# Kernel optimization log

Measured on AMD Instinct MI355X. Metric: run time of the kernel, lower is better.

The kernel has to match this reference:

```python
"""Hybrid chunk-causal streaming encoder trunk, DEPTH layers, final RMSNorm.

Input  x: (BATCH, SEQ, D_MODEL) float32.  Output: (BATCH, SEQ, D_MODEL).
Even layers: parallel head groups of multi-head latent attention (MLA, low-rank
q / kv compression + decoupled rotary key, block-causal chunk mask) and
stick-breaking attention (no softmax, no positions, strictly causal), sharing one
combined input projection and one output projection (outputs concatenated).
Odd layers: chunked band attention (own chunk + 8 previous chunks) with a learned
per-head bias indexed by clipped relative distance.
Every layer: pre-RMSNorm -> mixer -> residual add, pre-RMSNorm -> SwiGLU -> residual add.
"""
import functools
import jax, jax.numpy as jnp
from jax import lax

D_MODEL = 1024
BATCH = 8
SEQ = 2048
DEPTH = 2

CHUNK = 64
Q_BLOCK = 128
MLA_HEADS = 8
MLA_NOPE = 64
MLA_ROPE = 32
MLA_V = 64
Q_LORA = 384
KV_LORA = 256
ROPE_THETA = 10000.0
SB_HEADS = 8
SB_DIM = 64
C_HEADS = 16
C_DIM = 64
LEFT_CHUNKS = 8
BAND = (LEFT_CHUNKS + 1) * CHUNK
REL_CLIP = 256
D_FF = -(-8 * D_MODEL // (3 * 256)) * 256
EVEN_IN = Q_LORA + KV_LORA + MLA_ROPE + 3 * SB_HEADS * SB_DIM
MIX_EVEN = MLA_HEADS * MLA_V + SB_HEADS * SB_DIM
MIX_ODD = C_HEADS * C_DIM
N_EVEN = (DEPTH + 1) // 2
N_ODD = DEPTH // 2
RMS_EPS = 1e-6


def rms_norm(x, g):
    x32 = x.astype(jnp.float32)
    y = x32 * lax.rsqrt(jnp.mean(x32 * x32, axis=-1, keepdims=True) + RMS_EPS)
    return (y * g.astype(jnp.float32)).astype(x.dtype)


def rope_tables(seq, dim):
    pos = jnp.arange(seq, dtype=jnp.float32)
    inv_freq = ROPE_THETA ** (-jnp.arange(0, dim, 2, dtype=jnp.float32) / dim)
    ang = pos[:, None] * inv_freq[None, :]
    return jnp.cos(ang), jnp.sin(ang)


def apply_rope(x, cos, sin):
    half = x.shape[-1] // 2
    c, s = cos.astype(x.dtype), sin.astype(x.dtype)
    x1, x2 = x[..., :half], x[..., half:]
    return jnp.concatenate([x1 * c - x2 * s, x2 * c + x1 * s], axis=-1)


def swiglu(u, w_gate, w_up, w_down):
    return (jax.nn.silu(u @ w_gate) * (u @ w_up)) @ w_down


def mla_stick_breaking_mixer(u, w_in, g_cq, w_uq, g_ckv, w_ukv, w_out):
    """Parallel head groups: MLA (8 heads) | stick-breaking (8 heads). u: (B,S,D)."""
    bsz, seq, _ = u.shape
    proj = u @ w_in
    o1 = Q_LORA
    o2 = o1 + KV_LORA
    o3 = o2 + MLA_ROPE
    nb = SB_HEADS * SB_DIM
    c_q, c_kv, k_r = proj[..., :o1], proj[..., o1:o2], proj[..., o2:o3]
    q_b = proj[..., o3:o3 + nb].reshape(bsz, seq, SB_HEADS, SB_DIM)
    k_b = proj[..., o3 + nb:o3 + 2 * nb].reshape(bsz, seq, SB_HEADS, SB_DIM)
    v_b = proj[..., o3 + 2 * nb:].reshape(bsz, seq, SB_HEADS, SB_DIM)

    cos, sin = rope_tables(seq, MLA_ROPE)
    q_a = (rms_norm(c_q, g_cq) @ w_uq).reshape(bsz, seq, MLA_HEADS, MLA_NOPE + MLA_ROPE)
    q_a = jnp.concatenate([q_a[..., :MLA_NOPE],
                           apply_rope(q_a[..., MLA_NOPE:], cos[:, None, :], sin[:, None, :])], axis=-1)
    kv = (rms_norm(c_kv, g_ckv) @ w_ukv).reshape(bsz, seq, MLA_HEADS, MLA_NOPE + MLA_V)
    k_rope = apply_rope(k_r, cos, sin)
    k_a = jnp.concatenate([kv[..., :MLA_NOPE],
                           jnp.broadcast_to(k_rope[:, :, None, :], (bsz, seq, MLA_HEADS, MLA_ROPE))], axis=-1)
    v_a = kv[..., MLA_NOPE:]
    scale_a = (MLA_NOPE + MLA_ROPE) ** -0.5
    scale_b = SB_DIM ** -0.5

    outs_a, outs_b = [], []
    for blk in range(seq // Q_BLOCK):
        t0 = blk * Q_BLOCK
        kend = t0 + Q_BLOCK
        t_pos = t0 + jnp.arange(Q_BLOCK)[:, None]
        s_pos = jnp.arange(kend)[None, :]
        s_a = jnp.einsum('bqhd,bkhd->bhqk', q_a[:, t0:kend], k_a[:, :kend]).astype(jnp.float32) * scale_a
        chunk_ok = (s_pos // CHUNK) <= (t_pos // CHUNK)
        p_a = jax.nn.softmax(jnp.where(chunk_ok, s_a, -jnp.inf), axis=-1)
        outs_a.append(jnp.einsum('bhqk,bkhd->bqhd', p_a.astype(v_a.dtype), v_a[:, :kend]))
        z = jnp.einsum('bqhd,bkhd->bhqk', q_b[:, t0:kend], k_b[:, :kend]).astype(jnp.float32) * scale_b
        before = s_pos < t_pos
        log_keep = jnp.where(before, jax.nn.log_sigmoid(-z), 0.0)
        log_between = lax.cumsum(log_keep, axis=3, reverse=True) - log_keep
        w_b = jnp.where(before, jnp.exp(jax.nn.log_sigmoid(z) + log_between), 0.0)
        outs_b.append(jnp.einsum('bhqk,bkhd->bqhd', w_b.astype(v_b.dtype), v_b[:, :kend]))

    o_a = jnp.concatenate(outs_a, axis=1).reshape(bsz, seq, MLA_HEADS * MLA_V)
    o_b = jnp.concatenate(outs_b, axis=1).reshape(bsz, seq, SB_HEADS * SB_DIM)
    return jnp.concatenate([o_a, o_b], axis=-1) @ w_out


def chunk_band_mixer(u, w_qkv, rel_bias, w_out):
    """Each chunk attends to itself and the previous LEFT_CHUNKS chunks. u: (B,S,D)."""
    bsz, seq, _ = u.shape
    n_chunks = seq // CHUNK
    qkv = (u @ w_qkv).reshape(bsz, n_chunks, CHUNK, 3, C_HEADS, C_DIM)
    q, k, v = qkv[:, :, :, 0], qkv[:, :, :, 1], qkv[:, :, :, 2]
    pad = ((0, 0), (LEFT_CHUNKS, 0), (0, 0), (0, 0), (0, 0))
    k_p = jnp.pad(k, pad)
    v_p = jnp.pad(v, pad)
    scores = jnp.concatenate(
        [jnp.einsum('bnqhd,bnkhd->bnhqk', q, k_p[:, i:i + n_chunks]) for i in range(LEFT_CHUNKS + 1)],
        axis=-1).astype(jnp.float32) * (C_DIM ** -0.5)
    q_in = jnp.arange(CHUNK)[:, None]
    j = jnp.arange(BAND)[None, :]
    rel = (LEFT_CHUNKS - j // CHUNK) * CHUNK + q_in - j % CHUNK
    bias = rel_bias[:, jnp.clip(rel, -REL_CLIP, REL_CLIP) + REL_CLIP]
    valid = (jnp.arange(n_chunks)[:, None] - LEFT_CHUNKS + j // CHUNK) >= 0
    scores = scores + bias.astype(jnp.float32)[None, None]
    p = jax.nn.softmax(jnp.where(valid[None, :, None, None, :], scores, -jnp.inf), axis=-1).astype(v.dtype)
    parts = [jnp.einsum('bnhqk,bnkhd->bnqhd', p[..., i * CHUNK:(i + 1) * CHUNK], v_p[:, i:i + n_chunks])
             for i in range(LEFT_CHUNKS + 1)]
    o = functools.reduce(jnp.add, parts)
    return o.reshape(bsz, seq, MIX_ODD) @ w_out


def setup_inputs(seed: int = 0) -> dict:
    key = jax.random.key(seed)
    ks = jax.random.split(key, 17)
    f32 = jnp.float32

    def nrm(k, shape, fan_in):
        return jax.random.normal(k, shape, f32) * (fan_in ** -0.5)

    def gain(k, shape):
        return 1.0 + 0.05 * jax.random.normal(k, shape, f32)

    return {
        "x": jax.random.normal(ks[0], (BATCH, SEQ, D_MODEL), f32),
        "ev_w_in": nrm(ks[1], (N_EVEN, D_MODEL, EVEN_IN), D_MODEL),
        "ev_g_cq": gain(ks[2], (N_EVEN, Q_LORA)),
        "ev_w_uq": nrm(ks[3], (N_EVEN, Q_LORA, MLA_HEADS * (MLA_NOPE + MLA_ROPE)), Q_LORA),
        "ev_g_ckv": gain(ks[4], (N_EVEN, KV_LORA)),
        "ev_w_ukv": nrm(ks[5], (N_EVEN, KV_LORA, MLA_HEADS * (MLA_NOPE + MLA_V)), KV_LORA),
        "ev_w_out": nrm(ks[6], (N_EVEN, MIX_EVEN, D_MODEL), MIX_EVEN),
        "od_w_qkv": nrm(ks[7], (N_ODD, D_MODEL, 3 * MIX_ODD), D_MODEL),
        "od_rel_bias": 0.1 * jax.random.normal(ks[8], (N_ODD, C_HEADS, 2 * REL_CLIP + 1), f32),
        "od_w_out": nrm(ks[9], (N_ODD, MIX_ODD, D_MODEL), MIX_ODD),
        "g_mix": gain(ks[10], (DEPTH, D_MODEL)),
        "g_ffn": gain(ks[11], (DEPTH, D_MODEL)),
        "w_gate": nrm(ks[12], (DEPTH, D_MODEL, D_FF), D_MODEL),
        "w_up": nrm(ks[13], (DEPTH, D_MODEL, D_FF), D_MODEL),
        "w_down": nrm(ks[14], (DEPTH, D_FF, D_MODEL), D_FF),
        "g_final": gain(ks[15], (D_MODEL,)),
    }


def reference(x, ev_w_in, ev_g_cq, ev_w_uq, ev_g_ckv, ev_w_ukv, ev_w_out,
              od_w_qkv, od_rel_bias, od_w_out, g_mix, g_ffn, w_gate, w_up, w_down, g_final):
    h = x
    for layer in range(DEPTH):
        u = rms_norm(h, g_mix[layer])
        if layer % 2 == 0:
            i = layer // 2
            h = h + mla_stick_breaking_mixer(u, ev_w_in[i], ev_g_cq[i], ev_w_uq[i],
                                             ev_g_ckv[i], ev_w_ukv[i], ev_w_out[i])
        else:
            i = layer // 2
            h = h + chunk_band_mixer(u, od_w_qkv[i], od_rel_bias[i], od_w_out[i])
        u = rms_norm(h, g_ffn[layer])
        h = h + swiglu(u, w_gate[layer], w_up[layer], w_down[layer])
    return rms_norm(h, g_final)
```

## Files before the change

### kernel.hip

```cpp
#include <hip/hip_runtime.h>
#include <hip/hip_cooperative_groups.h>
#include <cstdio>
#include <cstdint>
namespace cg = cooperative_groups;
#define REP_MLA 1
#define REP_SB 1
#define REP_BAND 1
#define REP_GU 1

#define LAS __attribute__((address_space(3)))
typedef unsigned short bf16_t;
typedef short bf16x8 __attribute__((ext_vector_type(8)));
typedef float f32x4 __attribute__((ext_vector_type(4)));
typedef float f32x2 __attribute__((ext_vector_type(2)));
typedef unsigned u32x4 __attribute__((ext_vector_type(4)));
typedef unsigned u32x2 __attribute__((ext_vector_type(2)));

constexpr int MTOK = 16384, SEQ = 2048, DM = 1024, DFF = 2816;
constexpr int NPROJ = 2208, NPROJ_P = 2304;
constexpr int C_CKV = 384, C_KR = 640, C_QB = 672, C_KB = 1184, C_VB = 1696;
constexpr int NQA = 768, NKVA = 1024, NQKV = 3072;
constexpr float RMS_EPS = 1e-6f;
constexpr float LOG2E = 1.4426950408889634f;
constexpr float QSCALE_A = 0.10206207261596577f * LOG2E;
// ... 342 lines not shown
            PG8_LDA(At, 0, 1); PG8_STAGE(PG8_SB(0, 0), b2, voffB); PG8_STAGE(PG8_SB(0, 1), b2 + hstepB, voffB); PG8_STAGE(PG8_SA(0, 0), a2, voffA);
            PG8_WAIT_V(8); PG8_WAIT_L(0); PG8_BAR; PG8_MMA(1, 0, At, B0); PG8_MMA(1, 1, At, B1); PG8_BAR; PG8_SCHED;
            PG8_LDB(B0, 1, 0); PG8_LDB(B1, 1, 1); PG8_SCHED; PG8_LDA(At, 1, 0); PG8_STAGE(PG8_SA(0, 1), a2 + hstepA, voffA);
            PG8_WAIT_V(8); PG8_WAIT_L(0); PG8_BAR; PG8_MMA(0, 0, At, B0); PG8_MMA(0, 1, At, B1); PG8_BAR; PG8_SCHED;
            PG8_LDA(At, 1, 1); PG8_STAGE(PG8_SB(1, 0), b3, voffB); PG8_STAGE(PG8_SB(1, 1), b3 + hstepB, voffB); PG8_STAGE(PG8_SA(1, 0), a3, voffA);
            PG8_WAIT_V(8); PG8_WAIT_L(0); PG8_BAR; PG8_MMA(1, 0, At, B0); PG8_MMA(1, 1, At, B1); PG8_BAR; PG8_SCHED;
            } else {
            PG8_LDB(B0, 0, 0); PG8_SCHED; PG8_LDA(At, 0, 0); PG8_STAGE(PG8_SA(1, 1), a1 + hstepA, voffA);
            PG8_WAIT_L(8); PG8_BAR; PG8_WAIT_L(0); PG8_MMA(0, 0, At, B0); PG8_BAR; PG8_SCHED;
            PG8_LDB(B1, 0, 1); PG8_STAGE(PG8_SB(0, 0), b2, voffB);
            PG8_BAR; PG8_WAIT_L(0); PG8_MMA(0, 1, At, B1); PG8_BAR;
            PG8_LDA(At, 0, 1); PG8_STAGE(PG8_SA(0, 0), a2, voffA);
            PG8_BAR; PG8_WAIT_L(0); PG8_MMA(1, 0, At, B0); PG8_BAR; PG8_SCHED;
            PG8_STAGE(PG8_SB(0, 1), b2 + hstepB, voffB);
            PG8_WAIT_V(6); PG8_BAR; PG8_MMA(1, 1, At, B1); PG8_BAR;
            PG8_LDB(B0, 1, 0); PG8_SCHED; PG8_LDA(At, 1, 0); PG8_STAGE(PG8_SA(0, 1), a2 + hstepA, voffA);
            PG8_WAIT_L(8); PG8_BAR; PG8_WAIT_L(0); PG8_MMA(0, 0, At, B0); PG8_BAR; PG8_SCHED;
            PG8_LDB(B1, 1, 1); PG8_STAGE(PG8_SB(1, 0), b3, voffB);
            PG8_BAR; PG8_WAIT_L(0); PG8_MMA(0, 1, At, B1); PG8_BAR;
            PG8_LDA(At, 1, 1); PG8_STAGE(PG8_SA(1, 0), a3, voffA);
            PG8_BAR; PG8_WAIT_L(0); PG8_MMA(1, 0, At, B0); PG8_BAR; PG8_SCHED;
            PG8_STAGE(PG8_SB(1, 1), b3 + hstepB, voffB);
            PG8_WAIT_V(6); PG8_BAR; PG8_MMA(1, 1, At, B1); PG8_BAR;
            }
        }
        if constexpr (ALIGN_EPI) { if (wr == 0) PG8_BAR; }
        if constexpr (!Epi::AFTER_DRAIN) { E(acc, cur, wr, wc, fr, fq); S.done(cur); }
        if (!has_next) break;
#pragma unroll
        for (int a = 0; a < 2; ++a)
#pragma unroll
            for (int b = 0; b < 2; ++b)
#pragma unroll
                for (int m = 0; m < 4; ++m)
#pragma unroll
                    for (int n = 0; n < 2; ++n) acc[a][b][m][n] = (f32x4){0.f, 0.f, 0.f, 0.f};
        cur = nxt; cA = nA; cB = nB; ++ui;
        if constexpr (ALIGN_EPI) { if (wr == 1) PG8_BAR; }
    }
    PG8_WAIT_V(0);
    if constexpr (!ALIGN_EPI) { if (wr == 0) PG8_BAR; }
    PG8_BAR;
    if constexpr (Epi::AFTER_DRAIN) { E.fused(acc, cur, wr, wc, fr, fq, lds, wid, lane); S.done(cur); }
#undef PG8_SA
#undef PG8_SB
#undef PG8_STAGE
#undef PG8_LDA
#undef PG8_LDB
#undef PG8_MMA
#undef PG8_WAIT_V
#undef PG8_WAIT_L
#undef PG8_BAR
#undef PG8_SCHED
}
template <class Epi>
__device__ __forceinline__ void gemm_fast(LAS unsigned char* lds, const bf16_t* A, int lda, const bf16_t* Bt, int ldb, int M, int N, int K, const Epi& E) {
    Gemm g{A, Bt, M, N, K, lda, ldb}; StaticOrder S; S.init(M, N, (int)gridDim.x, (int)blockIdx.x);
    gemm_phase<Epi, StaticOrder, !Epi::AFTER_DRAIN, true>(lds, g, S, E);
}

__device__ __forceinline__ void p0_item(const float* W, int K, int N, const float* g, bf16_t* WT, int ldt, int mode, LAS float* scr, int item, int lane) {
    const int nblk = N / 32, kb = item / nblk, nb = item % nblk, k0 = 64 * kb, n0 = 32 * nb;
    { const int kr = lane >> 3, ch = lane & 7; f32x4 v[8];
#pragma unroll
      for (int i = 0; i < 8; ++i) v[i] = *(const f32x4*)(W + (size_t)(k0 + 8 * i + kr) * N + n0 + 4 * ch);
#pragma unroll
      for (int i = 0; i < 8; ++i) { const int kk = 8 * i + kr; const float gs = g ? g[k0 + kk] : 1.0f; LAS float* d = scr + kk * 33 + 4 * ch; d[0] = v[i][0] * gs; d[1] = v[i][1] * gs; d[2] = v[i][2] * gs; d[3] = v[i][3] * gs; } }
    asm volatile("s_waitcnt lgkmcnt(0)" ::: "memory");
    const int c = lane & 7;
#pragma unroll
    for (int j = 0; j < 4; ++j) {
        const int n = (lane >> 3) + 8 * j; const LAS float* s = scr + (8 * c) * 33 + n;
        u32x4 o; o.x = cvt_pk_bf16(s[0 * 33], s[1 * 33]); o.y = cvt_pk_bf16(s[2 * 33], s[3 * 33]); o.z = cvt_pk_bf16(s[4 * 33], s[5 * 33]); o.w = cvt_pk_bf16(s[6 * 33], s[7 * 33]);
        const int nn = n0 + n; const int row = (mode == 0) ? nn : ((nn >> 7) * 256 + (mode == 2 ? 128 : 0) + (nn & 127));
        *(u32x4*)(WT + (size_t)row * ldt + k0 + 8 * c) = o;
    }
    asm volatile("s_waitcnt lgkmcnt(0)" ::: "memory");
}


typedef float f32x16 __attribute__((ext_vector_type(16)));
constexpr int AT_VSTR = 72;
constexpr int AT_KBUF = 64 * 104 * 2, AT_VBUF = 64 * AT_VSTR * 2;
constexpr int AT_OFF_K = 0, AT_OFF_V = 2 * AT_KBUF, AT_OFF_BIAS = 2 * AT_KBUF + 2 * AT_VBUF, AT_OFF_FLAG = AT_OFF_BIAS + 2304;
__device__ __forceinline__ int crow16(int r, int hi) { return (r & 3) + 8 * (r >> 2) + 4 * hi; }
__device__ __forceinline__ int vperm(int key) { const int k16 = key & 15; return (key & ~15) + 8 * ((k16 >> 2) & 1) + 4 * (k16 >> 3) + (k16 & 3); }
__device__ __forceinline__ bf16x8 pack8(float a0, float a1, float a2, float a3, float a4, float a5, float a6, float a7) {
    u32x4 w; w.x = cvt_pk_bf16(a0, a1); w.y = cvt_pk_bf16(a2, a3); w.z = cvt_pk_bf16(a4, a5); w.w = cvt_pk_bf16(a6, a7); return __builtin_bit_cast(bf16x8, w);
}

__device__ __forceinline__ float max3f(float a, float b, float c) { return __builtin_fmaxf(__builtin_fmaxf(a, b), c); }
template <int MODE>
__device__ __forceinline__ void attn_unit(LAS unsigned char* lds, int q0, const bf16_t* Qp, int ldq, const bf16_t* Kp, int ldk, const bf16_t* Krp, int ldkr, const bf16_t* Vp, int ldv, bf16_t* Op, const float* bias_g) {
    constexpr int DQK = (MODE == 0) ? 96 : 64, NDD = DQK / 16, KSTR = DQK + 8;
    int tid_ = threadIdx.x; asm volatile("" : "+v"(tid_));
    const int tid = tid_, lane = tid & 63, wid = __builtin_amdgcn_readfirstlane(tid >> 6), l31 = lane & 31, hi = lane >> 5;
    const int t0w = q0 + 32 * wid, trow = t0w + l31, nq = t0w >> 6;
    LAS float* biasl = (LAS float*)(lds + AT_OFF_BIAS);
    LAS int* flags = (LAS int*)(lds + AT_OFF_FLAG);
    if (MODE == 2) { for (int i = tid; i < 513; i += NTHREADS) biasl[i] = bias_g[i] * LOG2E; }
    bf16x8 qf[NDD];
#pragma unroll
    for (int dd = 0; dd < NDD; ++dd) qf[dd] = *(const bf16x8*)(Qp + (size_t)trow * ldq + 16 * dd + 8 * hi);
    f32x16 o0, o1;
#pragma unroll
    for (int r = 0; r < 16; ++r) { o0[r] = 0.f; o1[r] = 0.f; }
    float mref = 0.f, lrow = 0.f, carry = 0.f; bool first = true;
    f32x16 negm;
#pragma unroll
    for (int r = 0; r < 16; ++r) negm[r] = 0.f;
    const int kt_hi = (q0 + 255) >> 6;
    int kt_lo = 0; if (MODE == 2) { kt_lo = (q0 >> 6) - 8; if (kt_lo < 0) kt_lo = 0; }
    const int nt = kt_hi - kt_lo + 1;
    const int skey = tid >> 3, sch = tid & 7, rkey = tid >> 2, rch = tid & 3;
    const int vcol = vperm(lane);
    u32x4 kreg, krreg, vreg;
#define AT_KT(i) ((MODE == 1) ? (kt_hi - (i)) : (kt_lo + (i)))
#define AT_LOAD(kt) do { const size_t kb_ = (size_t)(kt) * 64; \
        kreg = *(const u32x4*)(Kp + (kb_ + skey) * ldk + sch * 8); \
        if (MODE == 0) { if (tid < 256) krreg = *(const u32x4*)(Krp + (kb_ + rkey) * ldkr + rch * 8); } \
        vreg = *(const u32x4*)(Vp + (kb_ + lane) * ldv + wid * 8); } while (0)
#define AT_STORE(bufi) do { LAS bf16_t* Ks_ = (LAS bf16_t*)(lds + AT_OFF_K + (bufi) * AT_KBUF); LAS bf16_t* Vt_ = (LAS bf16_t*)(lds + AT_OFF_V + (bufi) * AT_VBUF); \
        *(LAS u32x4*)(Ks_ + skey * KSTR + sch * 8) = kreg; \
        if (MODE == 0) { if (tid < 256) *(LAS u32x4*)(Ks_ + rkey * KSTR + 64 + rch * 8) = krreg; } \
        LAS bf16_t* vd_ = Vt_ + (wid * 8) * AT_VSTR + vcol; \
        vd_[0 * AT_VSTR] = (bf16_t)(vreg.x & 0xffffu); vd_[1 * AT_VSTR] = (bf16_t)(vreg.x >> 16); vd_[2 * AT_VSTR] = (bf16_t)(vreg.y & 0xffffu); vd_[3 * AT_VSTR] = (bf16_t)(vreg.y >> 16); \
        vd_[4 * AT_VSTR] = (bf16_t)(vreg.z & 0xffffu); vd_[5 * AT_VSTR] = (bf16_t)(vreg.z >> 16); vd_[6 * AT_VSTR] = (bf16_t)(vreg.w & 0xffffu); vd_[7 * AT_VSTR] = (bf16_t)(vreg.w >> 16); } while (0)
    AT_LOAD(AT_KT(0)); AT_STORE(0);
    __syncthreads();
    for (int i = 0; i < nt; ++i) {
        const int kt = AT_KT(i);
        if (i + 1 < nt) AT_LOAD(AT_KT(i + 1));
        bool part;
        if (MODE == 0) part = (kt <= nq);
        else if (MODE == 1) part = (64 * kt <= t0w + 30);
        else part = (kt <= nq) && (kt >= nq - 8);
        if (part) {
            const LAS bf16_t* Ks = (const LAS bf16_t*)(lds + AT_OFF_K + (i & 1) * AT_KBUF); const LAS bf16_t* Vt = (const LAS bf16_t*)(lds + AT_OFF_V + (i & 1) * AT_VBUF);
            f32x16 p0, p1;
            if (MODE == 1) {
#pragma unroll
                for (int r = 0; r < 16; ++r) { p0[r] = 0.f; p1[r] = 0.f; }
            } else { p0 = negm; p1 = negm; }
            bf16x8 ka[NDD], kb[NDD], va[4], vb[4];
            constexpr int NH = (NDD > 4) ? 4 : NDD;
#pragma unroll
            for (int dd = 0; dd < NH; ++dd) { ka[dd] = *(const LAS bf16x8*)(Ks + l31 * KSTR + 16 * dd + 8 * hi); kb[dd] = *(const LAS bf16x8*)(Ks + (32 + l31) * KSTR + 16 * dd + 8 * hi); }
            __builtin_amdgcn_sched_barrier(0);
#pragma unroll
            for (int dd = 0; dd < NH; ++dd) { p0 = __builtin_amdgcn_mfma_f32_32x32x16_bf16(ka[dd], qf[dd], p0, 0, 0, 0); p1 = __builtin_amdgcn_mfma_f32_32x32x16_bf16(kb[dd], qf[dd], p1, 0, 0, 0);
                if (dd == 0) {
#pragma unroll
                    for (int d2 = NH; d2 < NDD; ++d2) { ka[d2] = *(const LAS bf16x8*)(Ks + l31 * KSTR + 16 * d2 + 8 * hi); kb[d2] = *(const LAS bf16x8*)(Ks + (32 + l31) * KSTR + 16 * d2 + 8 * hi); }
                } }
#pragma unroll
            for (int dd = NH; dd < NDD; ++dd) { p0 = __builtin_amdgcn_mfma_f32_32x32x16_bf16(ka[dd], qf[dd], p0, 0, 0, 0); p1 = __builtin_amdgcn_mfma_f32_32x32x16_bf16(kb[dd], qf[dd], p1, 0, 0, 0); }
            __builtin_amdgcn_sched_barrier(0);
#pragma unroll
            for (int jj = 0; jj < 4; ++jj) { va[jj] = *(const LAS bf16x8*)(Vt + l31 * AT_VSTR + 8 * hi + 16 * jj); vb[jj] = *(const LAS bf16x8*)(Vt + (32 + l31) * AT_VSTR + 8 * hi + 16 * jj); }
            __builtin_amdgcn_sched_barrier(0);
            if (MODE != 1) {
                if (MODE == 2) {
                    if (nq - kt >= 5) { const float cb = biasl[512];
#pragma unroll
                        for (int r = 0; r < 16; ++r) { p0[r] += cb; p1[r] += cb; }
                    } else {
                        const int relb = trow - 64 * kt - 4 * hi;
#pragma unroll
                        for (int r = 0; r < 16; ++r) {
                            int rel0 = relb - ((r & 3) + 8 * (r >> 2)); int rel1 = rel0 - 32;
                            rel0 = rel0 > 256 ? 256 : rel0; rel1 = rel1 > 256 ? 256 : rel1;
                            p0[r] += biasl[256 + rel0]; p1[r] += biasl[256 + rel1];
                        }
                    }
                }
                float mx = max3f(p0[0], p1[0], p0[1]);
#pragma unroll
                for (int r = 1; r < 15; r += 2) { mx = max3f(mx, p1[r], p0[r + 1]); mx = max3f(mx, p1[r + 1], p0[(r + 2 > 15) ? 15 : (r + 2)]); }
                mx = fmaxf(mx, p1[15]);
                mx = fmaxf(mx, __shfl_xor(mx, 32));
                if (first || __any(mx > 8.0f)) {
                    const float dl = first ? mx : fmaxf(mx, 0.f);
                    mref += dl;
#pragma unroll
                    for (int r = 0; r < 16; ++r) { p0[r] -= dl; p1[r] -= dl; }
                    if (!first) { const float f = __builtin_amdgcn_exp2f(-dl); lrow *= f;
#pragma unroll
                        for (int r = 0; r < 16; ++r) { o0[r] *= f; o1[r] *= f; } }
#pragma unroll
                    for (int r = 0; r < 16; ++r) negm[r] = -mref;
                    first = false;
                }
                float rs = 0.f;
#pragma unroll
                for (int r = 0; r < 16; ++r) { p0[r] = __builtin_amdgcn_exp2f(p0[r]); p1[r] = __builtin_amdgcn_exp2f(p1[r]); rs += p0[r] + p1[r]; }
                lrow += rs;
            } else {
                const bool need_mask = (64 * kt + 63 >= t0w);
                const int kvb = 64 * kt + 4 * hi;
                float gs[8], lkq0[16], lkq1[16];
#pragma unroll
                for (int g = 0; g < 8; ++g) {
                    float s4 = 0.f;
#pragma unroll
                    for (int c = 0; c < 4; ++c) {
                        const int r = 4 * (g & 3) + c;
                        const float z2 = ((g < 4) ? p0[r] : p1[r]) * (0.125f * LOG2E);
                        const float sp2 = fmaxf(z2, 0.f) + __builtin_amdgcn_logf(1.0f + __builtin_amdgcn_exp2f(-fabsf(z2)));
                        const bool valid = !need_mask || (kvb + 8 * g + c < trow);
                        const float lk = valid ? -sp2 : 0.f;
                        const float ls = valid ? (z2 - sp2) : -1e30f;
                        if (g < 4) { p0[r] = ls; } else { p1[r] = ls; }
                        s4 += lk;
                        if (g < 4) { lkq0[r] = lk; } else { lkq1[r] = lk; }
                    }
                    gs[g] = s4;
                }
                float run = 0.f, after[8];
#pragma unroll
                for (int g = 7; g >= 0; --g) { const float pg = __shfl_xor(gs[g], 32); after[g] = run + (hi == 0 ? pg : 0.f); run += gs[g] + pg; }
#pragma unroll
                for (int g = 0; g < 8; ++g) {
                    float suf = carry + after[g];
#pragma unroll
                    for (int c = 3; c >= 0; --c) {
                        const int r = 4 * (g & 3) + c;
                        if (g < 4) { p0[r] = __builtin_amdgcn_exp2f(p0[r] + suf); suf += lkq0[r]; } else { p1[r] = __builtin_amdgcn_exp2f(p1[r] + suf); suf += lkq1[r]; }
                    }
                }
                carry += run;
            }
            const bf16x8 pb0 = pack8(p0[0], p0[1], p0[2], p0[3], p0[4], p0[5], p0[6], p0[7]), pb1 = pack8(p0[8], p0[9], p0[10], p0[11], p0[12], p0[13], p0[14], p0[15]);
            const bf16x8 pb2 = pack8(p1[0], p1[1], p1[2], p1[3], p1[4], p1[5], p1[6], p1[7]), pb3 = pack8(p1[8], p1[9], p1[10], p1[11], p1[12], p1[13], p1[14], p1[15]);
            o0 = __builtin_amdgcn_mfma_f32_32x32x16_bf16(va[0], pb0, o0, 0, 0, 0); o1 = __builtin_amdgcn_mfma_f32_32x32x16_bf16(vb[0], pb0, o1, 0, 0, 0);
            o0 = __builtin_amdgcn_mfma_f32_32x32x16_bf16(va[1], pb1, o0, 0, 0, 0); o1 = __builtin_amdgcn_mfma_f32_32x32x16_bf16(vb[1], pb1, o1, 0, 0, 0);
            o0 = __builtin_amdgcn_mfma_f32_32x32x16_bf16(va[2], pb2, o0, 0, 0, 0); o1 = __builtin_amdgcn_mfma_f32_32x32x16_bf16(vb[2], pb2, o1, 0, 0, 0);
            o0 = __builtin_amdgcn_mfma_f32_32x32x16_bf16(va[3], pb3, o0, 0, 0, 0); o1 = __builtin_amdgcn_mfma_f32_32x32x16_bf16(vb[3], pb3, o1, 0, 0, 0);
        }
        if (i + 1 < nt) AT_STORE((i + 1) & 1);
        if (MODE == 1) { const int done = __all(carry < -151.0f) ? 1 : 0; if (lane == 0) flags[(i & 1) * 8 + wid] = done; }
        __syncthreads();
        if (MODE == 1) {
            int alld = 1;
#pragma unroll
            for (int w8 = 0; w8 < 8; ++w8) alld &= flags[(i & 1) * 8 + w8];
            if (alld) break;
        }
    }
    if (MODE == 1) __syncthreads();
    float inv = 1.0f;
    if (MODE != 1) { const float lt = lrow + __shfl_xor(lrow, 32); inv = 1.0f / lt; }
    bf16_t* orow = Op + (size_t)trow * DM + 4 * hi;
#pragma unroll
    for (int g = 0; g < 4; ++g) {
        u32x2 w0, w1;
        w0.x = cvt_pk_bf16(o0[4 * g] * inv, o0[4 * g + 1] * inv); w0.y = cvt_pk_bf16(o0[4 * g + 2] * inv, o0[4 * g + 3] * inv);
        w1.x = cvt_pk_bf16(o1[4 * g] * inv, o1[4 * g + 1] * inv); w1.y = cvt_pk_bf16(o1[4 * g + 2] * inv, o1[4 * g + 3] * inv);
        *(u32x2*)(orow + 8 * g) = w0; *(u32x2*)(orow + 32 + 8 * g) = w1;
    }
#undef AT_KT
#undef AT_LOAD
#undef AT_STORE
}


#define XB_TMO      128
#define XB_XCNT(j)  (256  + 64 * (j))
#define XB_XSUB(j)  (1280 + 64 * (j))
#define XB_XGEN(j)  (2304 + 64 * (j))
#define XB_TOP      3328
#define XB_TOPGEN   3392
#define XCD_BAR_WORDS 3456
#define XB_SPIN_CAP (1u << 18)
__device__ __forceinline__ unsigned xb_ld(unsigned* p)              { return __hip_atomic_load(p, __ATOMIC_RELAXED, __HIP_MEMORY_SCOPE_AGENT); }
__device__ __forceinline__ unsigned xb_add(unsigned* p, unsigned v) { return __hip_atomic_fetch_add(p, v, __ATOMIC_RELAXED, __HIP_MEMORY_SCOPE_AGENT); }
__device__ __forceinline__ unsigned xb_xcc_id() { return (unsigned)__builtin_amdgcn_s_getreg((3 << 11) | 20) & 0xFu; }
#define XB_SPIN(cond, bar) do { unsigned _sp = 0; while (cond) { __builtin_amdgcn_s_sleep(1); \
    if ((++_sp & 255u) == 0u) { if (xb_ld(&(bar)[XB_TMO])) break; if (_sp > XB_SPIN_CAP) { atomicAdd(&(bar)[XB_TMO], 1u); break; } } } } while (0)
struct XcdBarrier { unsigned* bar; unsigned x; volatile LAS unsigned* st; };
__device__ __forceinline__ XcdBarrier xcd_barrier_post(unsigned* bar, volatile LAS unsigned* st) {
    XcdBarrier b; b.bar = bar; b.x = xb_xcc_id(); b.st = st;
    if (threadIdx.x == 0) (void)xb_add(&bar[XB_XCNT(b.x)], 1u);
    return b;
}
__device__ __forceinline__ void xcd_barrier_complete(unsigned* bar, unsigned x, unsigned& nloc, unsigned& nx) {
    const unsigned G = gridDim.x * gridDim.y * gridDim.z;
    unsigned sum, cnt, mine, sp = 0u;
    for (;;) {
        sum = 0u; cnt = 0u; mine = 0u;
#pragma unroll
        for (unsigned j = 0; j < 16; ++j) { const unsigned c = xb_ld(&bar[XB_XCNT(j)]); sum += c; cnt += (c > 0u) ? 1u : 0u; mine = (j == x) ? c : mine; }
        if (sum == G) break;
        __builtin_amdgcn_s_sleep(1);
        if ((++sp & 255u) == 0u) { if (xb_ld(&bar[XB_TMO])) break; if (sp > XB_SPIN_CAP) { atomicAdd(&bar[XB_TMO], 1u); break; } }
    }
    nloc = mine > 0u ? mine : 1u; nx = cnt > 0u ? cnt : 1u;
}
__device__ __forceinline__ void xcd_barrier(const XcdBarrier& b) {
    asm volatile("s_waitcnt vmcnt(0)" ::: "memory");
    __syncthreads();
    if (threadIdx.x == 0) {
        unsigned* bar = b.bar;
        __builtin_amdgcn_s_waitcnt(0);
        unsigned nloc = b.st[0], nx = b.st[1];
        if (nloc == 0u) { xcd_barrier_complete(bar, b.x, nloc, nx); b.st[0] = nloc; b.st[1] = nx; }
        const unsigned old = xb_add(&bar[XB_XSUB(b.x)], 1u);
        const unsigned gen = old / nloc;
        if (old + 1u == (gen + 1u) * nloc) {
            __builtin_amdgcn_fence(__ATOMIC_RELEASE, "agent");
            asm volatile("s_waitcnt vmcnt(0)" ::: "memory");
            const unsigned og = xb_add(&bar[XB_TOP], 1u);
            const unsigned tg = og / nx;
            if (og + 1u == (tg + 1u) * nx) xb_add(&bar[XB_TOPGEN], 1u);
            else XB_SPIN(xb_ld(&bar[XB_TOPGEN]) == tg, bar);
            __builtin_amdgcn_fence(__ATOMIC_ACQUIRE, "agent");
            xb_add(&bar[XB_XGEN(b.x)], 1u);
            asm volatile("s_waitcnt vmcnt(0)" ::: "memory");
        } else {
            XB_SPIN(xb_ld(&bar[XB_XGEN(b.x)]) == gen, bar);
            __builtin_amdgcn_fence(__ATOMIC_ACQUIRE, "agent");
            asm volatile("s_waitcnt vmcnt(0)" ::: "memory");
        }
    }
    __syncthreads();
}

struct Args { const float* in[16]; float* out; unsigned char* ws; };

__device__ __forceinline__ void attn_mla_naive(const bf16_t* QA, const bf16_t* KVA, const bf16_t* PROJ, bf16_t* O) {
    const int nth = gridDim.x * NTHREADS;
    for (int w = blockIdx.x * NTHREADS + threadIdx.x; w < 8 * MTOK; w += nth) {
        const int h = w >> 14, row = w & (MTOK - 1), b = row >> 11, t = row & (SEQ - 1);
// ... 114 lines not shown
        if (r < I_G) { p0_item(args.in[12], DM, DFF, args.in[11], Wgu0, DM, 1, scr, r, lane); break; } r -= I_G; \
        if (r < I_G) { p0_item(args.in[13], DM, DFF, args.in[11], Wgu0, DM, 2, scr, r, lane); break; } r -= I_G; \
        if (r < I_D) { p0_item(args.in[14], DFF, DM, nullptr, Wd0, DFF, 0, scr, r, lane); break; } r -= I_D; \
        if (r < I_QKV) { p0_item(args.in[7], DM, NQKV, args.in[10] + DM, Wqkv, DM, 0, scr, r, lane); break; } r -= I_QKV; \
        if (r < I_O) { p0_item(args.in[9], DM, DM, nullptr, Wo1, DM, 0, scr, r, lane); break; } r -= I_O; \
        if (r < I_G) { p0_item(args.in[12] + (size_t)DM * DFF, DM, DFF, args.in[11] + DM, Wgu1, DM, 1, scr, r, lane); break; } r -= I_G; \
        if (r < I_G) { p0_item(args.in[13] + (size_t)DM * DFF, DM, DFF, args.in[11] + DM, Wgu1, DM, 2, scr, r, lane); break; } r -= I_G; \
        p0_item(args.in[14] + (size_t)DFF * DM, DFF, DM, nullptr, Wd1, DFF, 0, scr, r, lane); } while (0)
#define CONV_TAIL(first, lo, hi) do { if (G == 256 && (int)blockIdx.x >= (first)) { int tid_c = threadIdx.x; asm volatile("" : "+v"(tid_c)); const int lane = tid_c & 63, wave = __builtin_amdgcn_readfirstlane(tid_c >> 6); \
        LAS float* scr = (LAS float*)((LAS unsigned char*)lds + wave * 16384); \
        for (int it = (lo) + ((int)blockIdx.x - (first)) * 8 + wave; it < (hi); it += (G - (first)) * 8) CONV_ITEM(it); } } while (0)

__global__ void __launch_bounds__(NTHREADS) fwd_megakernel(Args args) {
    extern __shared__ __attribute__((aligned(16))) unsigned char lds[];
#ifdef USE_CG_SYNC
    cg::grid_group grid = cg::this_grid();
#define GRID_SYNC() grid.sync()
#else
    { volatile LAS unsigned* st0 = (volatile LAS unsigned*)((LAS unsigned char*)lds + LDS_BYTES - 64); if (threadIdx.x == 0) { st0[0] = 0u; st0[1] = 0u; } }
    __syncthreads();
    const XcdBarrier xbar = xcd_barrier_post((unsigned*)(args.ws + WS_CTL), (volatile LAS unsigned*)((LAS unsigned char*)lds + LDS_BYTES - 64));
#define GRID_SYNC() xcd_barrier(xbar)
#endif
#ifdef USE_NAIVE_GEMM
#define GEMM(A, lda, Bt, ldb, M, N, K, E) gemm_naive(A, lda, Bt, ldb, (M) / 256, (N) / 256, K, E)
#else
#define GEMM(A, lda, Bt, ldb, M, N, K, E) gemm_fast((LAS unsigned char*)lds, A, lda, Bt, ldb, M, N, K, E)
#endif
    const int G = gridDim.x;
    const int vcu = (G % 8 == 0) ? (int)(blockIdx.x % 8) * (G / 8) + (int)(blockIdx.x / 8) : (int)blockIdx.x;
    LAS unsigned char* ldsp = (LAS unsigned char*)lds;
    unsigned char* ws = args.ws;
    const float* x = args.in[0];
    float* out = args.out;
    u64* ssq = (u64*)(ws + WS_SSQ);
    f32x2* rope = (f32x2*)(ws + WS_ROPE);
    bf16_t* Win = (bf16_t*)(ws + WS_WIN); bf16_t* Wuq = (bf16_t*)(ws + WS_WUQ); bf16_t* Wukv = (bf16_t*)(ws + WS_WUKV); bf16_t* Wo0 = (bf16_t*)(ws + WS_WO0);
    bf16_t* Wgu0 = (bf16_t*)(ws + WS_WGU0); bf16_t* Wd0 = (bf16_t*)(ws + WS_WD0); bf16_t* Wqkv = (bf16_t*)(ws + WS_WQKV); bf16_t* Wo1 = (bf16_t*)(ws + WS_WO1);
    bf16_t* Wgu1 = (bf16_t*)(ws + WS_WGU1); bf16_t* Wd1 = (bf16_t*)(ws + WS_WD1);
    bf16_t* HB = (bf16_t*)(ws + WS_HB); bf16_t* PROJ = (bf16_t*)(ws + WS_A); bf16_t* QKV = (bf16_t*)(ws + WS_A); bf16_t* ACT = (bf16_t*)(ws + WS_A); bf16_t* ATT = (bf16_t*)(ws + WS_ATT);
    bf16_t* QA = (bf16_t*)((unsigned char*)out + OUT_QA); bf16_t* KVA = (bf16_t*)((unsigned char*)out + OUT_KVA);

    {
        const int tid = threadIdx.x, lane = tid & 63, wave = __builtin_amdgcn_readfirstlane(tid >> 6);
        LAS float* scr = (LAS float*)((LAS unsigned char*)lds + wave * 16384);
        const int gw = blockIdx.x * 8 + wave, NGW = G * 8;
        const bool offload = (G == 256);
        for (int it = gw; it < (offload ? CV_R0 : CV_NITEMS); it += NGW) CONV_ITEM(it);
        for (int i = blockIdx.x * NTHREADS + tid; i < (NPROJ_P - NPROJ) * DM / 8; i += G * NTHREADS) ((u32x4*)(Win + (size_t)NPROJ * DM))[i] = (u32x4){0u, 0u, 0u, 0u};
        for (int i = blockIdx.x * NTHREADS + tid; i < 6 * MTOK; i += G * NTHREADS) ssq[MTOK + i] = 0ull;
        for (int i = blockIdx.x * NTHREADS + tid; i < SEQ * 16; i += G * NTHREADS) {
            const int pos = i >> 4, fi = i & 15;
            const float inv_freq = __builtin_amdgcn_exp2f(-(float)fi * (13.287712379549449f / 16.0f));
            const float ang = (float)pos * inv_freq;
            float tr = ang * 0.15915494309189535f; tr -= floorf(tr);
            rope[i] = (f32x2){__builtin_amdgcn_cosf(tr), __builtin_amdgcn_sinf(tr)};
        }
        for (int m = gw; m < MTOK; m += NGW) {
            const f32x4* xr = (const f32x4*)(x + (size_t)m * DM) + lane; f32x4 v[4]; float s = 0.f;
#pragma unroll
            for (int j = 0; j < 4; ++j) { v[j] = xr[64 * j]; s += dot4(v[j]); }
            s = wave_sum(s);
            if (lane == 0) ssq[m] = ssq_fix(s);
#pragma unroll
            for (int j = 0; j < 4; ++j) { u32x2 w; w.x = cvt_pk_bf16(v[j][0], v[j][1]); w.y = cvt_pk_bf16(v[j][2], v[j][3]); *((u32x2*)(HB + (size_t)m * DM) + lane + 64 * j) = w; }
        }
    }
    GRID_SYNC();
    { EpiScale<0> E{PROJ, NPROJ_P, ssq, 1.0f / DM, ssq + MTOK, ssq + 2 * MTOK, rope}; GEMM(HB, DM, Win, DM, MTOK, NPROJ_P, DM, E); }
    CONV_TAIL(64, CV_R0, CV_R1);
    GRID_SYNC();
    { EpiScale<1> E{QA, NQA, ssq + MTOK, 1.0f / 384, nullptr, nullptr, rope}; GEMM(PROJ, NPROJ_P, Wuq, 384, MTOK, NQA, 384, E); }
    { EpiScale<2> E{KVA, NKVA, ssq + 2 * MTOK, 1.0f / 256, nullptr, nullptr, rope}; GEMM(PROJ + C_CKV, NPROJ_P, Wukv, 256, MTOK, NKVA, 256, E); }
    GRID_SYNC();
#ifdef NAIVE_ATTN
    attn_mla_naive(QA, KVA, PROJ, ATT);
    attn_sb_naive(PROJ, ATT);
#else
    for (int u = vcu; u < 256; u += G) {
        const int bh = u >> 2, j = u & 3, b = bh >> 3, h = bh & 7;
        const size_t rb = (size_t)b * SEQ;
        for (int k = 0; k < 2 * REP_MLA; ++k) { const int qt = (k & 1) ? 7 - j : j;
            attn_unit<0>(ldsp, 256 * qt, QA + rb * NQA + h * 96, NQA, KVA + rb * NKVA + h * 128, NKVA, PROJ + rb * NPROJ_P + C_KR, NPROJ_P, KVA + rb * NKVA + h * 128 + 64, NKVA, ATT + rb * DM + h * 64, nullptr); }
        for (int k = 0; k < 2 * REP_SB; ++k) { const int qt = (k & 1) ? 7 - j : j;
            attn_unit<1>(ldsp, 256 * qt, PROJ + rb * NPROJ_P + C_QB + h * 64, NPROJ_P, PROJ + rb * NPROJ_P + C_KB + h * 64, NPROJ_P, nullptr, 0, PROJ + rb * NPROJ_P + C_VB + h * 64, NPROJ_P, ATT + rb * DM + 512 + h * 64, nullptr); }
    }
#endif
    GRID_SYNC();
    { EpiResid E{HB, ssq + 3 * MTOK}; GEMM(ATT, DM, Wo0, DM, MTOK, DM, DM, E); }
    GRID_SYNC();
    for (int rep = 0; rep < REP_GU; ++rep) { EpiSwiglu E{ACT, ssq + 3 * MTOK}; GEMM(HB, DM, Wgu0, DM, MTOK, 2 * DFF, DM, E); }
    CONV_TAIL(128, CV_R1, CV_NITEMS);
    GRID_SYNC();
    { EpiResid E{HB, ssq + 4 * MTOK}; GEMM(ACT, DFF, Wd0, DFF, MTOK, DM, DFF, E); }
    GRID_SYNC();
    { EpiScale<3> E{QKV, NQKV, ssq + 4 * MTOK, 1.0f / DM, nullptr, nullptr, rope}; GEMM(HB, DM, Wqkv, DM, MTOK, NQKV, DM, E); }
    GRID_SYNC();
#ifdef NAIVE_ATTN
    attn_band_naive(QKV, args.in[8], ATT);
#else
    for (int u = vcu; u < 256; u += G) {
        const int bh = u >> 1, half = u & 1, b = bh >> 4, h = bh & 15;
        const size_t rb = (size_t)b * SEQ;
        for (int k = 0; k < 4 * REP_BAND; ++k)
            attn_unit<2>(ldsp, 256 * (2 * (k & 3) + half), QKV + rb * NQKV + h * 64, NQKV, QKV + rb * NQKV + 1024 + h * 64, NQKV, nullptr, 0, QKV + rb * NQKV + 2048 + h * 64, NQKV, ATT + rb * DM + h * 64, args.in[8] + h * 513);
    }
#endif
    GRID_SYNC();
    { EpiResid E{HB, ssq + 5 * MTOK}; GEMM(ATT, DM, Wo1, DM, MTOK, DM, DM, E); }
    GRID_SYNC();
    { EpiSwiglu E{ACT, ssq + 5 * MTOK}; GEMM(HB, DM, Wgu1, DM, MTOK, 2 * DFF, DM, E); }
    GRID_SYNC();
    if (G == 256) {
        EpiFinal E{HB, ssq + 6 * MTOK, (unsigned*)(args.ws + WS_CTL) + CW_PANEL, args.in[15], out};
        gemm_fast((LAS unsigned char*)lds, ACT, DFF, Wd1, DFF, MTOK, DM, DFF, E);
        return;
    }
    { EpiResid E{HB, ssq + 6 * MTOK}; GEMM(ACT, DFF, Wd1, DFF, MTOK, DM, DFF, E); }
    GRID_SYNC();
    {
        const int tid = threadIdx.x, lane = tid & 63, wave = __builtin_amdgcn_readfirstlane(tid >> 6); (void)tid;
        const int gw = blockIdx.x * 8 + wave, NGW = G * 8;
        const f32x4* gf = (const f32x4*)args.in[15] + lane;
        for (int m = gw; m < MTOK; m += NGW) {
            const float r = rsqrtf(ssq_get(ssq + 6 * MTOK, m) * (1.0f / DM) + RMS_EPS);
            f32x4* p = (f32x4*)(out + (size_t)m * DM) + lane; const u32x2* hp = (const u32x2*)(HB + (size_t)m * DM) + lane;
#pragma unroll
            for (int j = 0; j < 4; ++j) { const u32x2 hv = hp[64 * j]; const f32x4 g4 = gf[64 * j]; f32x4 o; o[0] = bflo(hv.x) * r * g4[0]; o[1] = bfhi(hv.x) * r * g4[1]; o[2] = bflo(hv.y) * r * g4[2]; o[3] = bfhi(hv.y) * r * g4[3]; p[64 * j] = o; }
        }
    }
}

extern "C" void kernel_launch(void* const* d_in, const int* in_sizes, int n_in, void* d_out, int out_size, void* d_ws, size_t ws_size, hipStream_t stream) {
    static int grid = 0;
    if (grid == 0) {
        int dev = 0, cus = 0, per_cu = 0;
        hipGetDevice(&dev);
        hipDeviceGetAttribute(&cus, hipDeviceAttributeMultiprocessorCount, dev);
        hipFuncSetAttribute((const void*)fwd_megakernel, hipFuncAttributeMaxDynamicSharedMemorySize, LDS_BYTES);
        hipOccupancyMaxActiveBlocksPerMultiprocessor(&per_cu, (const void*)fwd_megakernel, NTHREADS, LDS_BYTES);
        if (per_cu < 1) per_cu = 1;
        if (per_cu > 1) per_cu = 1;
        grid = cus * per_cu;
        if (n_in != 16 || out_size != MTOK * DM || ws_size < WS_END) { fprintf(stderr, "kernel_launch: unexpected shapes n_in %d out %d ws %zu\n", n_in, out_size, ws_size); }
    }
    Args a{};
    for (int i = 0; i < 16; ++i) a.in[i] = (const float*)d_in[i];
    a.out = (float*)d_out; a.ws = (unsigned char*)d_ws;
    hipMemsetAsync((char*)d_ws + WS_CTL, 0, CTL_BYTES, stream);
    void* kargs[] = {&a};
    hipError_t e = hipLaunchCooperativeKernel((const void*)fwd_megakernel, dim3(grid), dim3(NTHREADS), kargs, LDS_BYTES, stream);
    if (e != hipSuccess) fprintf(stderr, "cooperative launch failed: %s (grid %d)\n", hipGetErrorString(e), grid);
}
```

Before: 1.078 ms.

## Process two heads per block in stick-breaking and band attention with deeper prefetch

Adds a TWOH mode to the attention unit so that each block's 8 waves cover two heads, four waves per head, over a 128-row query tile instead of one head over 256 rows. K/V tiles for both heads are loaded side by side, and each block splits its LDS into two halves. The K/V global loads are now double-buffered in registers, prefetching two tiles ahead with a manually unrolled loop, and use a lighter barrier. The V fragment reads for stick-breaking are moved after the score math. Work distribution is rebalanced across query tiles for the SB and band passes. The intent is to hide global load latency and improve work balance, at the cost of more registers and more LDS.

```diff
diff --git a/kernel.hip b/kernel.hip
--- a/kernel.hip
+++ b/kernel.hip
@@ -448,7 +448,7 @@
 typedef float f32x16 __attribute__((ext_vector_type(16)));
 constexpr int AT_VSTR = 72;
 constexpr int AT_KBUF = 64 * 104 * 2, AT_VBUF = 64 * AT_VSTR * 2;
-constexpr int AT_OFF_K = 0, AT_OFF_V = 2 * AT_KBUF, AT_OFF_BIAS = 2 * AT_KBUF + 2 * AT_VBUF, AT_OFF_FLAG = AT_OFF_BIAS + 2304;
+constexpr int AT_OFF_K = 0, AT_OFF_V = 2 * AT_KBUF, AT_OFF_BIAS = 2 * AT_KBUF + 2 * AT_VBUF, AT_OFF_FLAG = AT_OFF_BIAS + 2304, AT_OFF_H1 = AT_OFF_FLAG + 256;
 __device__ __forceinline__ int crow16(int r, int hi) { return (r & 3) + 8 * (r >> 2) + 4 * hi; }
 __device__ __forceinline__ int vperm(int key) { const int k16 = key & 15; return (key & ~15) + 8 * ((k16 >> 2) & 1) + 4 * (k16 >> 3) + (k16 & 3); }
 __device__ __forceinline__ bf16x8 pack8(float a0, float a1, float a2, float a3, float a4, float a5, float a6, float a7) {
@@ -456,15 +456,19 @@
 }
 
 __device__ __forceinline__ float max3f(float a, float b, float c) { return __builtin_fmaxf(__builtin_fmaxf(a, b), c); }
-template <int MODE>
+template <int MODE, bool TWOH = false>
 __device__ __forceinline__ void attn_unit(LAS unsigned char* lds, int q0, const bf16_t* Qp, int ldq, const bf16_t* Kp, int ldk, const bf16_t* Krp, int ldkr, const bf16_t* Vp, int ldv, bf16_t* Op, const float* bias_g) {
     constexpr int DQK = (MODE == 0) ? 96 : 64, NDD = DQK / 16, KSTR = DQK + 8;
     int tid_ = threadIdx.x; asm volatile("" : "+v"(tid_));
     const int tid = tid_, lane = tid & 63, wid = __builtin_amdgcn_readfirstlane(tid >> 6), l31 = lane & 31, hi = lane >> 5;
-    const int t0w = q0 + 32 * wid, trow = t0w + l31, nq = t0w >> 6;
-    LAS float* biasl = (LAS float*)(lds + AT_OFF_BIAS);
+    const int hsel = TWOH ? (wid >> 2) : 0;
+    const int t0w = q0 + 32 * (TWOH ? (wid & 3) : wid), trow = t0w + l31, nq = t0w >> 6;
+    LAS unsigned char* ldsh = lds + hsel * AT_OFF_H1;
+    Qp += hsel * 64; Op += hsel * 64;
+    LAS float* biasl = (LAS float*)(ldsh + AT_OFF_BIAS);
     LAS int* flags = (LAS int*)(lds + AT_OFF_FLAG);
-    if (MODE == 2) { for (int i = tid; i < 513; i += NTHREADS) biasl[i] = bias_g[i] * LOG2E; }
+    float bz0 = 0.f, bz1 = 0.f, bz2 = 0.f, bz3 = 0.f;
+    if (MODE == 2) { bz0 = bias_g[tid]; if (tid == 0) bz1 = bias_g[512]; if (TWOH) { bz2 = bias_g[513 + tid]; if (tid == 0) bz3 = bias_g[513 + 512]; } }
     bf16x8 qf[NDD];
 #pragma unroll
     for (int dd = 0; dd < NDD; ++dd) qf[dd] = *(const bf16x8*)(Qp + (size_t)trow * ldq + 16 * dd + 8 * hi);
@@ -475,34 +479,30 @@
     f32x16 negm;
 #pragma unroll
     for (int r = 0; r < 16; ++r) negm[r] = 0.f;
-    const int kt_hi = (q0 + 255) >> 6;
+    const int kt_hi = (q0 + (TWOH ? 127 : 255)) >> 6;
     int kt_lo = 0; if (MODE == 2) { kt_lo = (q0 >> 6) - 8; if (kt_lo < 0) kt_lo = 0; }
     const int nt = kt_hi - kt_lo + 1;
     const int skey = tid >> 3, sch = tid & 7, rkey = tid >> 2, rch = tid & 3;
     const int vcol = vperm(lane);
-    u32x4 kreg, krreg, vreg;
+    u32x4 kregA, krregA, vregA, kreg2A, vreg2A, kregB, krregB, vregB, kreg2B, vreg2B;
 #define AT_KT(i) ((MODE == 1) ? (kt_hi - (i)) : (kt_lo + (i)))
-#define AT_LOAD(kt) do { const size_t kb_ = (size_t)(kt) * 64; \
-        kreg = *(const u32x4*)(Kp + (kb_ + skey) * ldk + sch * 8); \
-        if (MODE == 0) { if (tid < 256) krreg = *(const u32x4*)(Krp + (kb_ + rkey) * ldkr + rch * 8); } \
-        vreg = *(const u32x4*)(Vp + (kb_ + lane) * ldv + wid * 8); } while (0)
-#define AT_STORE(bufi) do { LAS bf16_t* Ks_ = (LAS bf16_t*)(lds + AT_OFF_K + (bufi) * AT_KBUF); LAS bf16_t* Vt_ = (LAS bf16_t*)(lds + AT_OFF_V + (bufi) * AT_VBUF); \
-        *(LAS u32x4*)(Ks_ + skey * KSTR + sch * 8) = kreg; \
-        if (MODE == 0) { if (tid < 256) *(LAS u32x4*)(Ks_ + rkey * KSTR + 64 + rch * 8) = krreg; } \
-        LAS bf16_t* vd_ = Vt_ + (wid * 8) * AT_VSTR + vcol; \
-        vd_[0 * AT_VSTR] = (bf16_t)(vreg.x & 0xffffu); vd_[1 * AT_VSTR] = (bf16_t)(vreg.x >> 16); vd_[2 * AT_VSTR] = (bf16_t)(vreg.y & 0xffffu); vd_[3 * AT_VSTR] = (bf16_t)(vreg.y >> 16); \
-        vd_[4 * AT_VSTR] = (bf16_t)(vreg.z & 0xffffu); vd_[5 * AT_VSTR] = (bf16_t)(vreg.z >> 16); vd_[6 * AT_VSTR] = (bf16_t)(vreg.w & 0xffffu); vd_[7 * AT_VSTR] = (bf16_t)(vreg.w >> 16); } while (0)
-    AT_LOAD(AT_KT(0)); AT_STORE(0);
-    __syncthreads();
-    for (int i = 0; i < nt; ++i) {
-        const int kt = AT_KT(i);
-        if (i + 1 < nt) AT_LOAD(AT_KT(i + 1));
-        bool part;
-        if (MODE == 0) part = (kt <= nq);
-        else if (MODE == 1) part = (64 * kt <= t0w + 30);
-        else part = (kt <= nq) && (kt >= nq - 8);
-        if (part) {
-            const LAS bf16_t* Ks = (const LAS bf16_t*)(lds + AT_OFF_K + (i & 1) * AT_KBUF); const LAS bf16_t* Vt = (const LAS bf16_t*)(lds + AT_OFF_V + (i & 1) * AT_VBUF);
+#define AT_PART(kt) ((MODE == 0) ? ((kt) <= nq) : (MODE == 1) ? (64 * (kt) <= t0w + 30) : (((kt) <= nq) && ((kt) >= nq - 8)))
+#define AT_LOAD(kt, S) do { const size_t kb_ = (size_t)(kt) * 64; \
+        kreg##S = *(const u32x4*)(Kp + (kb_ + skey) * ldk + sch * 8); \
+        if (MODE == 0) { krreg##S = *(const u32x4*)(Krp + (kb_ + (rkey & 63)) * ldkr + rch * 8); }     \
+        vreg##S = *(const u32x4*)(Vp + (kb_ + lane) * ldv + wid * 8); \
+        if (TWOH) { kreg2##S = *(const u32x4*)(Kp + (kb_ + skey) * ldk + 64 + sch * 8); vreg2##S = *(const u32x4*)(Vp + (kb_ + lane) * ldv + 64 + wid * 8); } } while (0)
+#define AT_VT8(dst, v) do { (dst)[0 * AT_VSTR] = (bf16_t)((v).x & 0xffffu); (dst)[1 * AT_VSTR] = (bf16_t)((v).x >> 16); (dst)[2 * AT_VSTR] = (bf16_t)((v).y & 0xffffu); (dst)[3 * AT_VSTR] = (bf16_t)((v).y >> 16); \
+        (dst)[4 * AT_VSTR] = (bf16_t)((v).z & 0xffffu); (dst)[5 * AT_VSTR] = (bf16_t)((v).z >> 16); (dst)[6 * AT_VSTR] = (bf16_t)((v).w & 0xffffu); (dst)[7 * AT_VSTR] = (bf16_t)((v).w >> 16); } while (0)
+#define AT_STORE(bufi, S) do { LAS bf16_t* Ks_ = (LAS bf16_t*)(lds + AT_OFF_K + (bufi) * AT_KBUF); LAS bf16_t* Vt_ = (LAS bf16_t*)(lds + AT_OFF_V + (bufi) * AT_VBUF); \
+        *(LAS u32x4*)(Ks_ + skey * KSTR + sch * 8) = kreg##S; \
+        if (MODE == 0) { if (tid < 256) *(LAS u32x4*)(Ks_ + rkey * KSTR + 64 + rch * 8) = krreg##S; } \
+        LAS bf16_t* vd_ = Vt_ + (wid * 8) * AT_VSTR + vcol; AT_VT8(vd_, vreg##S); \
+        if (TWOH) { LAS bf16_t* Ks2_ = (LAS bf16_t*)(lds + AT_OFF_H1 + AT_OFF_K + (bufi) * AT_KBUF); LAS bf16_t* ve_ = (LAS bf16_t*)(lds + AT_OFF_H1 + AT_OFF_V + (bufi) * AT_VBUF) + (wid * 8) * AT_VSTR + vcol; \
+            *(LAS u32x4*)(Ks2_ + skey * KSTR + sch * 8) = kreg2##S; AT_VT8(ve_, vreg2##S); } } while (0)
+#define AT_BAR() do { asm volatile("s_waitcnt lgkmcnt(0)" ::: "memory"); __builtin_amdgcn_s_barrier(); asm volatile("" ::: "memory"); } while (0)
+    auto compute = [&](int bufo, int kt) __attribute__((always_inline)) {
+            const LAS bf16_t* Ks = (const LAS bf16_t*)(ldsh + AT_OFF_K + bufo * AT_KBUF); const LAS bf16_t* Vt = (const LAS bf16_t*)(ldsh + AT_OFF_V + bufo * AT_VBUF);
             f32x16 p0, p1;
             if (MODE == 1) {
 #pragma unroll
@@ -522,8 +522,10 @@
 #pragma unroll
             for (int dd = NH; dd < NDD; ++dd) { p0 = __builtin_amdgcn_mfma_f32_32x32x16_bf16(ka[dd], qf[dd], p0, 0, 0, 0); p1 = __builtin_amdgcn_mfma_f32_32x32x16_bf16(kb[dd], qf[dd], p1, 0, 0, 0); }
             __builtin_amdgcn_sched_barrier(0);
-#pragma unroll
-            for (int jj = 0; jj < 4; ++jj) { va[jj] = *(const LAS bf16x8*)(Vt + l31 * AT_VSTR + 8 * hi + 16 * jj); vb[jj] = *(const LAS bf16x8*)(Vt + (32 + l31) * AT_VSTR + 8 * hi + 16 * jj); }
+            if (MODE != 1) {
+#pragma unroll
+                for (int jj = 0; jj < 4; ++jj) { va[jj] = *(const LAS bf16x8*)(Vt + l31 * AT_VSTR + 8 * hi + 16 * jj); vb[jj] = *(const LAS bf16x8*)(Vt + (32 + l31) * AT_VSTR + 8 * hi + 16 * jj); }
+            }
             __builtin_amdgcn_sched_barrier(0);
             if (MODE != 1) {
                 if (MODE == 2) {
@@ -596,24 +598,45 @@
                 }
                 carry += run;
             }
+            if (MODE == 1) {
+#pragma unroll
+                for (int jj = 0; jj < 4; ++jj) { va[jj] = *(const LAS bf16x8*)(Vt + l31 * AT_VSTR + 8 * hi + 16 * jj); vb[jj] = *(const LAS bf16x8*)(Vt + (32 + l31) * AT_VSTR + 8 * hi + 16 * jj); }
+            }
             const bf16x8 pb0 = pack8(p0[0], p0[1], p0[2], p0[3], p0[4], p0[5], p0[6], p0[7]), pb1 = pack8(p0[8], p0[9], p0[10], p0[11], p0[12], p0[13], p0[14], p0[15]);
             const bf16x8 pb2 = pack8(p1[0], p1[1], p1[2], p1[3], p1[4], p1[5], p1[6], p1[7]), pb3 = pack8(p1[8], p1[9], p1[10], p1[11], p1[12], p1[13], p1[14], p1[15]);
             o0 = __builtin_amdgcn_mfma_f32_32x32x16_bf16(va[0], pb0, o0, 0, 0, 0); o1 = __builtin_amdgcn_mfma_f32_32x32x16_bf16(vb[0], pb0, o1, 0, 0, 0);
             o0 = __builtin_amdgcn_mfma_f32_32x32x16_bf16(va[1], pb1, o0, 0, 0, 0); o1 = __builtin_amdgcn_mfma_f32_32x32x16_bf16(vb[1], pb1, o1, 0, 0, 0);
             o0 = __builtin_amdgcn_mfma_f32_32x32x16_bf16(va[2], pb2, o0, 0, 0, 0); o1 = __builtin_amdgcn_mfma_f32_32x32x16_bf16(vb[2], pb2, o1, 0, 0, 0);
             o0 = __builtin_amdgcn_mfma_f32_32x32x16_bf16(va[3], pb3, o0, 0, 0, 0); o1 = __builtin_amdgcn_mfma_f32_32x32x16_bf16(vb[3], pb3, o1, 0, 0, 0);
-        }
-        if (i + 1 < nt) AT_STORE((i + 1) & 1);
-        if (MODE == 1) { const int done = __all(carry < -151.0f) ? 1 : 0; if (lane == 0) flags[(i & 1) * 8 + wid] = done; }
-        __syncthreads();
-        if (MODE == 1) {
-            int alld = 1;
-#pragma unroll
-            for (int w8 = 0; w8 < 8; ++w8) alld &= flags[(i & 1) * 8 + w8];
-            if (alld) break;
-        }
-    }
-    if (MODE == 1) __syncthreads();
+            };
+    bool brk = false;
+#define AT_ITER(i, SL, SS) do { \
+        const int kt_ = AT_KT(i); \
+        AT_LOAD(AT_KT(((i) + 2 < nt) ? (i) + 2 : nt - 1), SL);        \
+        if (AT_PART(kt_)) compute((i) & 1, kt_); \
+        if ((i) + 1 < nt) AT_STORE(((i) + 1) & 1, SS); \
+        if (MODE == 1) { const int done_ = __all(carry < -151.0f) ? 1 : 0; if (lane == 0) flags[((i) & 1) * 8 + wid] = done_; } \
+        AT_BAR(); \
+        if (MODE == 1) { int alld_ = 1; \
+            _Pragma("unroll") for (int w8 = 0; w8 < 8; ++w8) alld_ &= flags[((i) & 1) * 8 + w8]; \
+            if (alld_) brk = true; } } while (0)
+    AT_LOAD(AT_KT(0), A);
+    AT_LOAD(AT_KT(nt > 1 ? 1 : 0), B);
+    if (MODE == 2) { ((LAS float*)(lds + AT_OFF_BIAS))[tid] = bz0 * LOG2E; if (tid == 0) ((LAS float*)(lds + AT_OFF_BIAS))[512] = bz1 * LOG2E;
+        if (TWOH) { ((LAS float*)(lds + AT_OFF_H1 + AT_OFF_BIAS))[tid] = bz2 * LOG2E; if (tid == 0) ((LAS float*)(lds + AT_OFF_H1 + AT_OFF_BIAS))[512] = bz3 * LOG2E; } }
+    AT_STORE(0, A);
+    AT_BAR();
+    for (int i = 0; i < nt; i += 2) {
+        AT_ITER(i, A, B);
+        if (brk || i + 1 >= nt) break;
+        AT_ITER(i + 1, B, A);
+        if (brk) break;
+    }
+    if (MODE == 1) { if (brk) AT_BAR(); }
+#undef AT_ITER
+#undef AT_PART
+#undef AT_VT8
+#undef AT_BAR
     float inv = 1.0f;
     if (MODE != 1) { const float lt = lrow + __shfl_xor(lrow, 32); inv = 1.0f / lt; }
     bf16_t* orow = Op + (size_t)trow * DM + 4 * hi;
@@ -894,8 +917,12 @@
         const size_t rb = (size_t)b * SEQ;
         for (int k = 0; k < 2 * REP_MLA; ++k) { const int qt = (k & 1) ? 7 - j : j;
             attn_unit<0>(ldsp, 256 * qt, QA + rb * NQA + h * 96, NQA, KVA + rb * NKVA + h * 128, NKVA, PROJ + rb * NPROJ_P + C_KR, NPROJ_P, KVA + rb * NKVA + h * 128 + 64, NKVA, ATT + rb * DM + h * 64, nullptr); }
-        for (int k = 0; k < 2 * REP_SB; ++k) { const int qt = (k & 1) ? 7 - j : j;
-            attn_unit<1>(ldsp, 256 * qt, PROJ + rb * NPROJ_P + C_QB + h * 64, NPROJ_P, PROJ + rb * NPROJ_P + C_KB + h * 64, NPROJ_P, nullptr, 0, PROJ + rb * NPROJ_P + C_VB + h * 64, NPROJ_P, ATT + rb * DM + 512 + h * 64, nullptr); }
+    }
+    for (int u = vcu; u < 256; u += G) {
+        const int bhp = u >> 3, j = u & 7, b = bhp >> 2, hp = bhp & 3;
+        const size_t rb = (size_t)b * SEQ;
+        for (int k = 0; k < 2 * REP_SB; ++k) { const int qt = (k & 1) ? 15 - j : j;
+            attn_unit<1, true>(ldsp, 128 * qt, PROJ + rb * NPROJ_P + C_QB + hp * 128, NPROJ_P, PROJ + rb * NPROJ_P + C_KB + hp * 128, NPROJ_P, nullptr, 0, PROJ + rb * NPROJ_P + C_VB + hp * 128, NPROJ_P, ATT + rb * DM + 512 + hp * 128, nullptr); }
     }
 #endif
     GRID_SYNC();
@@ -912,10 +939,10 @@
     attn_band_naive(QKV, args.in[8], ATT);
 #else
     for (int u = vcu; u < 256; u += G) {
-        const int bh = u >> 1, half = u & 1, b = bh >> 4, h = bh & 15;
+        const int bhp = u >> 2, j = u & 3, b = bhp >> 3, hp = bhp & 7;
         const size_t rb = (size_t)b * SEQ;
-        for (int k = 0; k < 4 * REP_BAND; ++k)
-            attn_unit<2>(ldsp, 256 * (2 * (k & 3) + half), QKV + rb * NQKV + h * 64, NQKV, QKV + rb * NQKV + 1024 + h * 64, NQKV, nullptr, 0, QKV + rb * NQKV + 2048 + h * 64, NQKV, ATT + rb * DM + h * 64, args.in[8] + h * 513);
+        for (int k = 0; k < 4 * REP_BAND; ++k) { const int kk = k & 3; const int qt = (kk == 0) ? j : (kk == 1) ? 7 - j : (kk == 2) ? 8 + j : 15 - j;
+            attn_unit<2, true>(ldsp, 128 * qt, QKV + rb * NQKV + hp * 128, NQKV, QKV + rb * NQKV + 1024 + hp * 128, NQKV, nullptr, 0, QKV + rb * NQKV + 2048 + hp * 128, NQKV, ATT + rb * DM + hp * 128, args.in[8] + (2 * hp) * 513); }
     }
 #endif
     GRID_SYNC();
```

New measurement: 1.069 ms. About the same (-0.8%).
